# Kernel optimization log

Measured on AMD Instinct MI355X. Metric: run time of the kernel, lower is better.

The kernel has to match this reference:

```python
import math
import jax
import jax.numpy as jnp
from jax import lax
import numpy as np

D_MODEL = 1024
BATCH = 16
SEQ = 4096
DEPTH = 4

CTX_LEN = 256
GRID_W = 64
D_MIX = D_MODEL
GROUP_W = D_MIX // 4
H_A = 4
HKV_A = 2
G_A = H_A // HKV_A
DH_A = GROUP_W // H_A
WINDOW = 128
BLK = 128
HY_W = GROUP_W
HY_ORDER = 2
HY_SHORT = 3
HY_BANDS = 16
HY_EMB = 1 + 2 * HY_BANDS
HY_HID = 64
HY_TARGET = 1e-2
HY_FAST = 0.3
HY_SLOW = 1.5
H_C = 4
DH_C = GROUP_W // H_C
CHUNK_C = 64
H_D = 4
DH_D = GROUP_W // (2 * H_D)
N_EXPERTS = 16
EC_CAPACITY = 2
D_EXPERT = D_MODEL
ROPE_BASE = 10000.0
EPS = 1e-6
NEG = -1e30
IN_SPLITS = (H_A * DH_A, HKV_A * DH_A, HKV_A * DH_A,
             3 * HY_W,
             H_C * DH_C, H_C * DH_C, H_C * DH_C, H_C * DH_C,
             4 * H_C,
             2 * H_D * DH_D, 2 * H_D * DH_D, 2 * H_D * DH_D)
IN_WIDTH = sum(IN_SPLITS)


def _rms(x, g):
    xf = x.astype(jnp.float32)
    y = xf * lax.rsqrt(jnp.mean(xf * xf, axis=-1, keepdims=True) + EPS)
    return y.astype(x.dtype) * g.astype(x.dtype)


def _split_cols(p):
    return jnp.split(p, np.cumsum(IN_SPLITS)[:-1].tolist(), axis=-1)


def _axial_tables(T, dh):
    rows = T // GRID_W
    r = jnp.broadcast_to(jnp.arange(rows, dtype=jnp.float32)[:, None], (rows, GRID_W)).reshape(T)
    col = jnp.broadcast_to(jnp.arange(GRID_W, dtype=jnp.float32)[None, :], (rows, GRID_W)).reshape(T)
    nf = dh // 4
    inv = ROPE_BASE ** (-jnp.arange(nf, dtype=jnp.float32) / nf)
    ang = jnp.stack([r[:, None] * inv, col[:, None] * inv], axis=1)
    return jnp.cos(ang), jnp.sin(ang)


def _rope2d(x, cos, sin):
    nf = x.shape[-1] // 4
    xr = x.reshape(*x.shape[:-1], 2, 2, nf)
    bshape = (x.shape[1],) + (1,) * (x.ndim - 3) + (2, nf)
    c = cos.reshape(bshape).astype(x.dtype)
    s = sin.reshape(bshape).astype(x.dtype)
    a, b = xr[..., 0, :], xr[..., 1, :]
    return jnp.stack([a * c - b * s, b * c + a * s], axis=-2).reshape(x.shape)


def _sink_softmax(s, sink):
    m = jnp.maximum(jnp.max(s, axis=-1, keepdims=True), sink)
    p = jnp.exp(s - m)
    return p / (jnp.sum(p, axis=-1, keepdims=True) + jnp.exp(sink - m))


def _window_gqa(qc, kc, vc, ql, kl, vl, q_gain, k_gain, sink, cos, sin, ctx_out):
    B, T = ql.shape[:2]
    S = kc.shape[1]
    nb = T // BLK
    scale = DH_A ** -0.5
    sink_hg = sink.astype(jnp.float32).reshape(HKV_A, G_A, 1, 1)
    kc = _rms(kc.reshape(B, S, HKV_A, DH_A), k_gain)
    vc = vc.reshape(B, S, HKV_A, DH_A)
    ql = _rope2d(_rms(ql.reshape(B, T, H_A, DH_A), q_gain), cos, sin)
    kl = _rope2d(_rms(kl.reshape(B, T, HKV_A, DH_A), k_gain), cos, sin)
    qb = ql.reshape(B, nb, BLK, HKV_A, G_A, DH_A)

    def windows(t):
        tp = jnp.pad(t, ((0, 0), (BLK, BLK), (0, 0), (0, 0))).reshape(B, nb + 2, BLK, HKV_A, DH_A)
        return jnp.concatenate([tp[:, :-2], tp[:, 1:-1], tp[:, 2:]], axis=2)

    kw = windows(kl)
    vw = windows(vl.reshape(B, T, HKV_A, DH_A))
    kpos = jnp.arange(-BLK, T + BLK).reshape(nb + 2, BLK)
    kpos = jnp.concatenate([kpos[:-2], kpos[1:-1], kpos[2:]], axis=1)
    qpos = jnp.arange(T).reshape(nb, BLK)
    valid = ((jnp.abs(qpos[:, :, None] - kpos[:, None, :]) <= WINDOW)
             & (kpos >= 0)[:, None, :] & (kpos < T)[:, None, :])
    s_loc = jnp.einsum('bnqhgd,bnkhd->bnhgqk', qb, kw).astype(jnp.float32) * scale
    s_loc = jnp.where(valid[None, :, None, None], s_loc, NEG)
    s_ctx = jnp.einsum('bnqhgd,bkhd->bnhgqk', qb, kc).astype(jnp.float32) * scale
    p = _sink_softmax(jnp.concatenate([s_loc, s_ctx], axis=-1), sink_hg).astype(vl.dtype)
    nk = 3 * BLK
    ol = (jnp.einsum('bnhgqk,bnkhd->bnqhgd', p[..., :nk], vw)
          + jnp.einsum('bnhgqk,bkhd->bnqhgd', p[..., nk:], vc)).reshape(B, T, H_A * DH_A)
    oc = None
    if ctx_out:
        qcg = _rms(qc.reshape(B, S, H_A, DH_A), q_gain).reshape(B, S, HKV_A, G_A, DH_A)
        sc = jnp.einsum('bqhgd,bkhd->bhgqk', qcg, kc).astype(jnp.float32) * scale
        pc = _sink_softmax(sc, sink_hg).astype(vc.dtype)
        oc = jnp.einsum('bhgqk,bkhd->bqhgd', pc, vc).reshape(B, S, H_A * DH_A)
    return oc, ol


def _hyena_spectra(L, fw1, fb1, freq, fw2, fb2, fw3):
    f32 = jnp.float32
    t = jnp.linspace(0.0, 1.0, L, dtype=f32)[:, None]
    w = 2.0 * math.pi * jnp.arange(L, dtype=f32)[:, None] / L
    bands = jnp.linspace(1e-4, HY_BANDS - 1, HY_BANDS, dtype=f32)
    z = jnp.concatenate([t, jnp.cos(bands * w), -jnp.sin(bands * w)], axis=-1)
    fr = freq.astype(f32)
    h = jnp.sin(fr * (z @ fw1.astype(f32) + fb1.astype(f32)))
    h = jnp.sin(fr * (h @ fw2.astype(f32) + fb2.astype(f32)))
    h = (h @ fw3.astype(f32)).reshape(L, 2, HY_ORDER, HY_W)
    deltas = jnp.abs(jnp.linspace(math.log(HY_TARGET) / HY_SLOW, math.log(HY_TARGET) / HY_FAST, HY_W, dtype=f32))
    h = h * jnp.exp(-t * deltas)[:, None, None, :]
    two_sided = jnp.concatenate([h[:, 0], jnp.zeros((1, HY_ORDER, HY_W), f32), jnp.flip(h[1:, 1], axis=0)], axis=0)
    two_sided = two_sided * lax.rsqrt(jnp.sum(two_sided * two_sided, axis=0, keepdims=True) + EPS)
    return jnp.fft.rfft(two_sided, axis=0)


def _fftconv(z, spec, bias):
    L = z.shape[1]
    zf = z.astype(jnp.float32)
    y = jnp.fft.irfft(jnp.fft.rfft(zf, n=2 * L, axis=1) * spec, n=2 * L, axis=1)[:, :L]
    return (y + zf * bias.astype(jnp.float32)).astype(z.dtype)


def _hyena_mixer(uc, ul, conv_w, fw1, fb1, freq, fw2, fb2, fw3, bias, ctx_out):
    def run(u):
        L = u.shape[1]
        up = jnp.pad(u, ((0, 0), (1, 1), (0, 0)))
        u = conv_w[0] * up[:, 0:L] + conv_w[1] * up[:, 1:L + 1] + conv_w[2] * up[:, 2:L + 2]
        v, x1, x2 = jnp.split(u, 3, axis=-1)
        spec = _hyena_spectra(L, fw1, fb1, freq, fw2, fb2, fw3)
        z = v
        for n, gate in enumerate((x1, x2)):
            z = gate * _fftconv(z, spec[:, n], bias[n])
        return z
    return (run(uc) if ctx_out else None), run(ul)


def _mlstm_scan(q, k, v, ig, lf, state, emit):
    B, H, T, d = q.shape
    nc = T // CHUNK_C

    def chunks(t):
        return jnp.moveaxis(t.reshape(B, H, nc, CHUNK_C, *t.shape[3:]), 2, 0)

    tril = jnp.tril(jnp.ones((CHUNK_C, CHUNK_C), dtype=bool))

    def step(carry, xs):
        C, n, m = carry
        qc, kc, vc, ic, fc = xs
        b = jnp.cumsum(fc, axis=-1)
        g_end = b[..., -1:] - b + ic
        m_new = jnp.maximum(b[..., -1] + m, jnp.max(g_end, axis=-1))
        w_prev = jnp.exp(b[..., -1] + m - m_new)
        w_tok = jnp.exp(g_end - m_new[..., None])
        C_new = w_prev[..., None, None] * C + jnp.einsum('bhs,bhse,bhsk->bhek', w_tok, vc, kc)
        n_new = w_prev[..., None] * n + jnp.einsum('bhs,bhsk->bhk', w_tok, kc)
        if not emit:
            return (C_new, n_new, m_new), None
        logw = jnp.where(tril, b[..., :, None] - b[..., None, :] + ic[..., None, :], NEG)
        inter = b + m[..., None]
        m_t = jnp.maximum(inter, jnp.max(logw, axis=-1))
        w_in = jnp.exp(inter - m_t)
        s = jnp.einsum('bhtk,bhsk->bhts', qc, kc) * jnp.exp(logw - m_t[..., None])
        num = w_in[..., None] * jnp.einsum('bhek,bhtk->bhte', C, qc) + jnp.einsum('bhts,bhse->bhte', s, vc)
        den = w_in * jnp.einsum('bhk,bhtk->bht', n, qc) + jnp.sum(s, axis=-1)
        h = num / jnp.maximum(jnp.abs(den), jnp.exp(-m_t))[..., None]
        return (C_new, n_new, m_new), h

    carry, hs = lax.scan(step, state, tuple(chunks(t) for t in (q, k, v, ig, lf)))
    if not emit:
        return None, carry
    return jnp.moveaxis(hs, 0, 2).reshape(B, H, T, d), carry


def _mlstm_mixer(pc, pl, b_gate, norm_gain, ctx_out):
    f32 = jnp.float32

    def prep(q, k, v, g):
        B, L = q.shape[:2]

        def heads(t):
            return jnp.swapaxes(t.reshape(B, L, H_C, DH_C), 1, 2).astype(f32)

        gates = jnp.moveaxis(g.reshape(B, L, 4, H_C).astype(f32) + b_gate.astype(f32), 1, -1)
        return heads(q), heads(k) * DH_C ** -0.5, heads(v), gates

    qc, kc, vc, oc_pre, gc = pc
    ql, kl, vl, ol_pre, gl = pl
    Qc, Kc, Vc, Gc = prep(qc, kc, vc, gc)
    Ql, Kl, Vl, Gl = prep(ql, kl, vl, gl)
    B = ql.shape[0]
    s0 = (jnp.zeros((B, H_C, DH_C, DH_C), f32), jnp.zeros((B, H_C, DH_C), f32), jnp.zeros((B, H_C), f32))
    lsig = jax.nn.log_sigmoid

    def flip(t):
        return jnp.flip(t, axis=2)

    hcf, sf = _mlstm_scan(Qc, Kc, Vc, Gc[:, 0], lsig(Gc[:, 2]), s0, ctx_out)
    hlf, _ = _mlstm_scan(Ql, Kl, Vl, Gl[:, 0], lsig(Gl[:, 2]), sf, True)
    hcb, sb = _mlstm_scan(flip(Qc), flip(Kc), flip(Vc), flip(Gc[:, 1]), flip(lsig(Gc[:, 3])), s0, ctx_out)
    hlb, _ = _mlstm_scan(flip(Ql), flip(Kl), flip(Vl), flip(Gl[:, 1]), flip(lsig(Gl[:, 3])), sb, True)

    def out(h, o_pre):
        B_, L = o_pre.shape[:2]
        h = jnp.swapaxes(h, 1, 2)
        o = jax.nn.sigmoid(o_pre.reshape(B_, L, H_C, DH_C).astype(f32))
        return (o * _rms(h, norm_gain)).astype(o_pre.dtype).reshape(B_, L, H_C * DH_C)

    yl = out(hlf + flip(hlb), ol_pre)
    yc = out(hcf + flip(hcb), oc_pre) if ctx_out else None
    return yc, yl


def _diff_attn(qc, kc, vc, ql, kl, vl, q_gain, k_gain, lq1, lk1, lq2, lk2, sub_gain, lam_init, cos, sin, ctx_out):
    B, T = ql.shape[:2]
    S = kc.shape[1]
    nb = T // BLK
    scale = DH_D ** -0.5
    f32 = jnp.float32
    lam = (jnp.exp(jnp.sum(lq1.astype(f32) * lk1.astype(f32)))
           - jnp.exp(jnp.sum(lq2.astype(f32) * lk2.astype(f32))) + lam_init)
    kc = _rms(kc.reshape(B, S, H_D, 2, DH_D), k_gain)
    vc = vc.reshape(B, S, H_D, 2 * DH_D)
    ql = _rope2d(_rms(ql.reshape(B, T, H_D, 2, DH_D), q_gain), cos, sin)
    kl = _rope2d(_rms(kl.reshape(B, T, H_D, 2, DH_D), k_gain), cos, sin)
    k_all = jnp.concatenate([kl, kc], axis=1)
    v_all = jnp.concatenate([vl.reshape(B, T, H_D, 2 * DH_D), vc], axis=1)

    def attend(q, k, v):
        s = jnp.einsum('bqhcd,bkhcd->bhcqk', q, k).astype(f32) * scale
        p = jax.nn.softmax(s, axis=-1)
        a = (p[:, :, 0] - lam * p[:, :, 1]).astype(v.dtype)
        return jnp.einsum('bhqk,bkhe->bqhe', a, v)

    def post(o):
# ... rest of the reference not shown
```

## Files before the change

### kernel.hip

```cpp
#define DUPMASK 0
#include <hip/hip_runtime.h>
#include <stdint.h>
#include <stdio.h>

typedef unsigned short bf16_t;
typedef short bf16x8 __attribute__((ext_vector_type(8)));
typedef short s16x4 __attribute__((ext_vector_type(4)));
typedef float f32x4 __attribute__((ext_vector_type(4)));
typedef float f32x16 __attribute__((ext_vector_type(16)));
typedef unsigned u32x4 __attribute__((ext_vector_type(4)));
typedef unsigned u32x2 __attribute__((ext_vector_type(2)));
#define LAS __attribute__((address_space(3)))

#define NB 16
#define TL 4096
#define TCX 256
#define DM 1024
#define NROWL 65536
#define NROWC 4096
#define NROW 69632
#define PW 2304
#define INW 3088
#define NEXP 16
#define CAPL 512
#define CAPC 32
#define SLOTS_E 8704
#define NSLOT 139264
#define DEPTH 4
#define NTHR 512
#define LDS_BYTES 155648
#define EPSF 1e-6f
#define LOG2E 1.4426950408889634f

// ... 18 lines not shown
constexpr size_t WS_WD    = al256(WS_WGU + (size_t)NEXP * 2048 * DM * 2);
constexpr size_t WS_P     = al256(WS_WD + (size_t)NEXP * DM * DM * 2);
constexpr size_t WS_UT    = al256(WS_P + (size_t)NROW * PW * 2);
constexpr size_t WS_XE    = al256(WS_UT + (size_t)768 * NROW * 2);
constexpr size_t WS_END   = al256(WS_XE + (size_t)NSLOT * DM * 2);
constexpr size_t WS_HID   = WS_P;
constexpr size_t WS_MLA   = WS_XE;
constexpr size_t WS_MLN   = al256(WS_MLA + (size_t)128 * 68 * 4096 * 2);
constexpr size_t WS_YT    = al256(WS_MLN + (size_t)128 * 68 * 64 * 4);
static_assert(WS_YT + (size_t)256 * NROW * 2 <= WS_END, "alias overflow");
static_assert((size_t)NSLOT * DM * 2 <= (size_t)NROW * PW * 2, "hid alias overflow");

struct Params {
    const float* in[34];
    float* out;
    unsigned char* ws;
};
enum { I_X = 0, I_C, I_CTX, I_CCTX, I_WADA, I_BADA, I_N1G, I_N2G, I_WIN, I_BGATE, I_AQN, I_AKN, I_ASINK, I_HYCONV, I_FW1, I_FB1, I_FREQ, I_FW2, I_FB2, I_FW3,
       I_HYBIAS, I_MLNORM, I_DQN, I_DKN, I_LQ1, I_LK1, I_LQ2, I_LK2, I_DSUB, I_WOUT, I_WROUTER, I_WEG, I_WEU, I_WED };

__device__ __forceinline__ int my_tid() { int t = threadIdx.x; asm volatile("" : "+v"(t)); return t; }
#define GAS __attribute__((address_space(1)))
__device__ __forceinline__ unsigned char* launder_ws(unsigned char* q) { GAS unsigned char* g = (GAS unsigned char*)q; asm volatile("" : "+s"(g)); return (unsigned char*)g; }
#define CAS __attribute__((address_space(4)))
__device__ __forceinline__ const float* pin_ptr(int i) { const CAS char* ka = (const CAS char*)__builtin_amdgcn_kernarg_segment_ptr(); asm volatile("" : "+s"(ka));
    const GAS float* g = *(const GAS float* const CAS*)(ka + 8 * i); return (const float*)g; }
#define PIN(i) pin_ptr(i)
#define POUT() ((float*)pin_ptr(34))
__device__ __forceinline__ float bf2f(bf16_t v) { return __uint_as_float((unsigned)v << 16); }
__device__ __forceinline__ bf16_t f2bf(float f) { unsigned u = __float_as_uint(f); u += 0x7fffu + ((u >> 16) & 1u); return (bf16_t)(u >> 16); }
__device__ __forceinline__ unsigned pack_bf16(float lo, float hi) { return (unsigned)f2bf(lo) | ((unsigned)f2bf(hi) << 16); }
__device__ __forceinline__ float bflo(unsigned w) { return __uint_as_float(w << 16); }
__device__ __forceinline__ float bfhi(unsigned w) { return __uint_as_float(w & 0xffff0000u); }
__device__ __forceinline__ float wave_sum(float v) {
#pragma unroll
    for (int o = 32; o >= 1; o >>= 1) v += __shfl_xor(v, o);
    return v;
}
__device__ __forceinline__ float wave_max(float v) {
#pragma unroll
    for (int o = 32; o >= 1; o >>= 1) v = fmaxf(v, __shfl_xor(v, o));
    return v;
}
__device__ __forceinline__ float fast_exp2(float x) { return __builtin_amdgcn_exp2f(x); }
__device__ __forceinline__ float log_sigmoid(float x) { return fminf(x, 0.f) - log1pf(expf(-fabsf(x))); }

#define XB_TMO      128
#define XB_XCNT(j)  (256  + 64 * (j))
#define XB_XSUB(j)  (1280 + 64 * (j))
#define XB_XGEN(j)  (2304 + 64 * (j))
#define XB_TOP      3328
#define XB_TOPGEN   3392
#define XCD_BAR_WORDS 3456
#define XB_SPIN_CAP (1u << 22)

__device__ __forceinline__ unsigned xb_ld(unsigned* p)              { return __hip_atomic_load(p, __ATOMIC_RELAXED, __HIP_MEMORY_SCOPE_AGENT); }
__device__ __forceinline__ unsigned xb_add(unsigned* p, unsigned v) { return __hip_atomic_fetch_add(p, v, __ATOMIC_RELAXED, __HIP_MEMORY_SCOPE_AGENT); }
__device__ __forceinline__ unsigned xb_xcc_id() { return (unsigned)__builtin_amdgcn_s_getreg((3 << 11) | 20) & 0xFu; }
#define XB_SPIN(cond, bar) do { unsigned _sp = 0; while (cond) { __builtin_amdgcn_s_sleep(1); \
    if ((++_sp & 255u) == 0u) { if (xb_ld(&(bar)[XB_TMO])) break; if (_sp > XB_SPIN_CAP) { atomicAdd(&(bar)[XB_TMO], 1u); break; } } } } while (0)

struct XcdBarrier { unsigned* bar; unsigned x; volatile LAS unsigned* st; };

__device__ __forceinline__ XcdBarrier xcd_barrier_post(unsigned* bar, volatile LAS unsigned* st) {
    XcdBarrier b; b.bar = bar; b.x = xb_xcc_id(); b.st = st;
    if (threadIdx.x == 0) (void)xb_add(&bar[XB_XCNT(b.x)], 1u);
    return b;
}
__device__ __forceinline__ void xcd_barrier_complete(unsigned* bar, unsigned x, unsigned& nloc, unsigned& nx) {
    const unsigned G = gridDim.x * gridDim.y * gridDim.z;
    unsigned sum, cnt, mine, sp = 0u;
    for (;;) {
        sum = 0u; cnt = 0u; mine = 0u;
#pragma unroll
        for (unsigned j = 0; j < 16; ++j) { const unsigned c = xb_ld(&bar[XB_XCNT(j)]); sum += c; cnt += (c > 0u) ? 1u : 0u; mine = (j == x) ? c : mine; }
// ... 343 lines not shown
    __device__ __forceinline__ void operator()(const f32x4 (&acc)[2][2][4][2], const Unit& u, int wr, int wc, int fr, int fq) const {
        const float* src; float* dst; const float* gt; int rbase;
        if (u.pm < 256) { src = srcL; dst = dstL; rbase = u.pm * 256; gt = MOD + (size_t)(u.pm >> 4) * 6144 + 2048; }
        else { src = srcC; dst = dstC; rbase = (u.pm - 256) * 256; gt = MOD + (size_t)16 * 6144 + 2048; }
        const int row0 = rbase + wr * 64 + fr, col0 = u.pn * 256 + wc * 32 + 4 * fq;
        f32x4 gv[2][2];
#pragma unroll
        for (int bj = 0; bj < 2; ++bj)
#pragma unroll
            for (int n = 0; n < 2; ++n) gv[bj][n] = *(const f32x4*)(gt + col0 + bj * 128 + n * 16);
#pragma unroll
        for (int ai = 0; ai < 2; ++ai)
#pragma unroll
            for (int m = 0; m < 4; ++m) { const size_t off = (size_t)(row0 + ai * 128 + m * 16) * DM + col0;
#pragma unroll
                for (int bj = 0; bj < 2; ++bj)
#pragma unroll
                    for (int n = 0; n < 2; ++n) { const f32x4 s = *(const f32x4*)(src + off + bj * 128 + n * 16);
                        *(f32x4*)(dst + off + bj * 128 + n * 16) = s + gv[bj][n] * acc[ai][bj][m][n]; } }
    } };

__device__ __forceinline__ f32x16 mma32(const bf16_t* A, int lda, const bf16_t* Bt, int ldb, int K, f32x16 acc, int lane) {
    const int r = lane & 31, h = lane >> 5;
    const bf16_t* ap = A + r * lda + 8 * h; const bf16_t* bp = Bt + r * ldb + 8 * h;
    for (int k = 0; k < K; k += 16) {
        const bf16x8 a = *(const bf16x8*)(ap + k); const bf16x8 b = *(const bf16x8*)(bp + k);
        acc = __builtin_amdgcn_mfma_f32_32x32x16_bf16(a, b, acc, 0, 0, 0);
    }
    return acc;
}
#define CROW(reg, lane) (((reg) & 3) + 8 * ((reg) >> 2) + 4 * ((lane) >> 5))
typedef short v4i16_t __attribute__((ext_vector_type(4)));
__device__ __forceinline__ s16x4 tr_read(const LAS unsigned char* ptr) { return __builtin_bit_cast(s16x4, __builtin_amdgcn_ds_read_tr16_b64_v4i16((LAS v4i16_t*)ptr)); }
__device__ __forceinline__ void transpose_tile(unsigned char* smem, const float* __restrict__ src, int src_ld, int src_col0, int k0, bf16_t* __restrict__ dst, int n0) {
    float* tile = (float*)smem;
    const int t = my_tid();
#pragma unroll
    for (int p = 0; p < 2; ++p) {
        const int j = (t >> 4) + 32 * p;
        const float4 v = *(const float4*)(src + (size_t)(k0 + j) * src_ld + src_col0 + (t & 15) * 4);
        float* d = tile + j * 65 + (t & 15) * 4; d[0] = v.x; d[1] = v.y; d[2] = v.z; d[3] = v.w;
    }
    __syncthreads();
    { const int i = t >> 3, kc = (t & 7) * 8;
      u32x4 w;
      w.x = pack_bf16(tile[(kc + 0) * 65 + i], tile[(kc + 1) * 65 + i]); w.y = pack_bf16(tile[(kc + 2) * 65 + i], tile[(kc + 3) * 65 + i]);
      w.z = pack_bf16(tile[(kc + 4) * 65 + i], tile[(kc + 5) * 65 + i]); w.w = pack_bf16(tile[(kc + 6) * 65 + i], tile[(kc + 7) * 65 + i]);
      *(u32x4*)(dst + (size_t)(n0 + i) * DM + k0 + kc) = w; }
    __syncthreads();
}

template <int PART>
__device__ __forceinline__ void phase_W(const Params& p, int l, unsigned char* smem) {
    unsigned char* ws = launder_ws(p.ws);
    const int tid = my_tid(), G = gridDim.x, bid = blockIdx.x;
    if (PART == 0 && bid == 0) {
        float2* rA = (float2*)(ws + WS_ROPE); float2* rD = rA + 64 * 16;
        for (int idx = tid; idx < 64 * 16; idx += NTHR) { const int pos = idx >> 4, f = idx & 15; const float inv = powf(10000.0f, -(float)f / 16.0f); float sn, cs; sincosf((float)pos * inv, &sn, &cs); rA[idx] = make_float2(cs, sn); }
        for (int idx = tid; idx < 64 * 8; idx += NTHR) { const int pos = idx >> 3, f = idx & 7; const float inv = powf(10000.0f, -(float)f / 8.0f); float sn, cs; sincosf((float)pos * inv, &sn, &cs); rD[idx] = make_float2(cs, sn); }
    }
    if (PART == 0) { int4* inv4 = (int4*)(ws + WS_INV); const int n4 = NROW * 16 / 4;
      for (int i = bid * NTHR + tid; i < n4; i += G * NTHR) inv4[i] = make_int4(-1, -1, -1, -1); }
    const float* w_in = PIN(I_WIN) + (size_t)l * DM * INW;
    const float* w_out = PIN(I_WOUT) + (size_t)l * DM * DM;
    const float* weg = PIN(I_WEG) + (size_t)l * NEXP * DM * DM;
    const float* weu = PIN(I_WEU) + (size_t)l * NEXP * DM * DM;
    const float* wed = PIN(I_WED) + (size_t)l * NEXP * DM * DM;
    bf16_t* WinT = (bf16_t*)(ws + WS_U) + (size_t)NROW * DM;
    bf16_t* WoutT = (bf16_t*)(ws + WS_WOUT);
    bf16_t* WguT = (bf16_t*)(ws + WS_WGU);
    bf16_t* WdT = (bf16_t*)(ws + WS_WD);
    const int N_IN = 768, N_OUT = 256, N_GU = 8192, N_D = 4096, N_ADA = 96, N_HID = 544;
    const int NCVT = N_IN + N_OUT + N_GU + N_D;
    const int total = (PART == 2) ? (N_ADA + N_HID) : (PART == 1 ? NCVT : NCVT + N_ADA + N_HID);
    for (int it = bid; it < total; it += G) {
        int x = (PART == 2) ? it + NCVT : it;
        if (x < N_IN) { const int nt = x >> 4, kt = x & 15, n0 = nt * 64;
            int sc; if (n0 < 512) sc = n0; else if (n0 < 1536) sc = n0 + 768; else if (n0 < 2304) sc = n0 + 784; else sc = n0 - 1792;
            transpose_tile(smem, w_in, INW, sc, kt * 64, WinT, n0); continue; }
        x -= N_IN;
        if (x < N_OUT) { const int nt = x >> 4, kt = x & 15; transpose_tile(smem, w_out, DM, nt * 64, kt * 64, WoutT, nt * 64); continue; }
        x -= N_OUT;
        if (x < N_GU) { const int e = x >> 9, r = x & 511, nt = r >> 4, kt = r & 15, n0 = nt * 64;
            const int j = n0 >> 8, rr = n0 & 255;
            const float* src = (rr < 128 ? weg : weu) + (size_t)e * DM * DM;
            const int sc = j * 128 + (rr & 127);
            transpose_tile(smem, src, DM, sc, kt * 64, WguT + (size_t)e * 2048 * DM, n0); continue; }
        x -= N_GU;
        if (x < N_D) { const int e = x >> 8, r = x & 255, nt = r >> 4, kt = r & 15;
            transpose_tile(smem, wed + (size_t)e * DM * DM, DM, nt * 64, kt * 64, WdT + (size_t)e * DM * DM, nt * 64); continue; }
        x -= N_D;
        if (x < N_ADA) {
            const int n0 = x * 64;
            float* sv = (float*)smem;
            float* red = sv + 17 * 1024;
            const float* c = PIN(I_C); const float* cc = PIN(I_CCTX);
            for (int idx = tid; idx < 17 * 1024; idx += NTHR) { const int r = idx >> 10, k = idx & 1023; const float v = r < 16 ? c[r * 1024 + k] : cc[k]; sv[idx] = v / (1.0f + expf(-v)); }
            __syncthreads();
            const int w = tid >> 6, lane = tid & 63;
            float acc[17];
#pragma unroll
            for (int r = 0; r < 17; ++r) acc[r] = 0.f;
            const float* wa = PIN(I_WADA) + (size_t)l * DM * 6144 + n0 + lane;
#pragma unroll 2
            for (int k = 128 * w; k < 128 * w + 128; ++k) { const float wv = wa[(size_t)k * 6144];
#pragma unroll
                for (int r = 0; r < 17; ++r) acc[r] += sv[r * 1024 + k] * wv; }
#pragma unroll
            for (int r = 0; r < 17; ++r) red[(w * 17 + r) * 64 + lane] = acc[r];
            __syncthreads();
            float* MOD = (float*)(ws + WS_MOD + (size_t)(l & 1) * MOD_BYTES); const float* ba = PIN(I_BADA) + (size_t)l * 6144;
            for (int idx = tid; idx < 17 * 64; idx += NTHR) { const int r = idx >> 6, j = idx & 63; float s = ba[n0 + j];
#pragma unroll
                for (int ww = 0; ww < 8; ++ww) s += red[(ww * 17 + r) * 64 + j];
                MOD[(size_t)r * 6144 + n0 + j] = s; }
            __syncthreads();
            continue; }
        x -= N_ADA;
        {
            const bool isc = x >= 512; const int L = isc ? 256 : 4096; const int lagbase = (isc ? x - 512 : x) * 8;
            float* zf = (float*)smem;
            float* h1s = zf + 8 * 36;
            const int li = tid >> 6, j = tid & 63, lag = lagbase + li;
            if (j < 33) { float v;
// ... 35 lines not shown
    const float* xc = (WHICH == 1 && l == 0) ? PIN(I_CTX) : (const float*)(ws + WS_CTX);
    const int rstride = gridDim.x * 8;
    float4 cur[4];
    { const int row = blockIdx.x * 8 + wave; const float* src = row < NROWL ? xl + (size_t)row * DM : xc + (size_t)(row - NROWL) * DM;
#pragma unroll
      for (int i = 0; i < 4; ++i) cur[i] = *(const float4*)(src + 256 * i + 4 * lane); }
    const int nrows = (WHICH == 2 && l == DEPTH - 1) ? NROWL : NROW;
    for (int row = blockIdx.x * 8 + wave; row < nrows; row += rstride) {
        float4 nxt[4];
        { const int r2 = row + rstride < nrows ? row + rstride : row; const float* s2 = r2 < NROWL ? xl + (size_t)r2 * DM : xc + (size_t)(r2 - NROWL) * DM;
#pragma unroll
          for (int i = 0; i < 4; ++i) nxt[i] = *(const float4*)(s2 + 256 * i + 4 * lane); }
        const float* mod = MOD + (size_t)(row < NROWL ? (row >> 12) : 16) * 6144 + (WHICH == 1 ? 0 : 3072);
        float ss = 0.f;
#pragma unroll
        for (int i = 0; i < 4; ++i) ss += cur[i].x * cur[i].x + cur[i].y * cur[i].y + cur[i].z * cur[i].z + cur[i].w * cur[i].w;
        ss = wave_sum(ss);
        const float inv = rsqrtf(ss * (1.0f / 1024.0f) + EPSF);
        float part[16];
#pragma unroll
        for (int j = 0; j < 16; ++j) part[j] = 0.f;
#pragma unroll
        for (int i = 0; i < 4; ++i) { const int k = 256 * i + 4 * lane;
            const float4 v = cur[i];
            const float4 g = *(const float4*)(gain + k), sh = *(const float4*)(mod + k), sc = *(const float4*)(mod + 1024 + k);
            float4 h; h.x = v.x * inv * g.x * (1.f + sc.x) + sh.x; h.y = v.y * inv * g.y * (1.f + sc.y) + sh.y; h.z = v.z * inv * g.z * (1.f + sc.z) + sh.z; h.w = v.w * inv * g.w * (1.f + sc.w) + sh.w;
            u32x2 w; w.x = pack_bf16(h.x, h.y); w.y = pack_bf16(h.z, h.w);
            *(u32x2*)(U + (size_t)row * DM + k) = w;
#pragma unroll
            for (int j = 0; j < 16; ++j) { const float4 wv = *(const float4*)(Wg + j * 1024 + k); part[j] += h.x * wv.x + h.y * wv.y + h.z * wv.z + h.w * wv.w; }
            asm volatile("" ::: "memory"); }
#pragma unroll
        for (int i = 0; i < 4; ++i) cur[i] = nxt[i];
        float v8[8], v4[4], v2[2], v1;
        { const bool up = (lane & 32) != 0;
#pragma unroll
          for (int j = 0; j < 8; ++j) { const float send = up ? part[j] : part[8 + j], keep = up ? part[8 + j] : part[j]; v8[j] = keep + __shfl_xor(send, 32); } }
        { const bool up = (lane & 16) != 0;
#pragma unroll
          for (int j = 0; j < 4; ++j) { const float send = up ? v8[j] : v8[4 + j], keep = up ? v8[4 + j] : v8[j]; v4[j] = keep + __shfl_xor(send, 16); } }
        { const bool up = (lane & 8) != 0;
#pragma unroll
          for (int j = 0; j < 2; ++j) { const float send = up ? v4[j] : v4[2 + j], keep = up ? v4[2 + j] : v4[j]; v2[j] = keep + __shfl_xor(send, 8); } }
        { const bool up = (lane & 4) != 0; const float send = up ? v2[0] : v2[1], keep = up ? v2[1] : v2[0]; v1 = keep + __shfl_xor(send, 4); }
        v1 += __shfl_xor(v1, 2); v1 += __shfl_xor(v1, 1);
        const int jx = ((lane >> 5) & 1) * 8 + ((lane >> 4) & 1) * 4 + ((lane >> 3) & 1) * 2 + ((lane >> 2) & 1);
        float val = v1;
        if (WHICH == 2) { const float mx = wave_max(v1); const float e = expf(v1 - mx); const float sum = wave_sum(e) * 0.25f; val = e / sum; }
        if ((lane & 3) == 0) outv[(size_t)row * 16 + jx] = val;
    }
    __syncthreads();
}

__device__ __forceinline__ void phase_prep(const Params& p, int l, unsigned char* smem) {
    unsigned char* ws = launder_ws(p.ws);
    const int tid = my_tid(), lane = tid & 63, wave = tid >> 6;
    float2* ropeA = (float2*)smem;
    float2* ropeD = ropeA + 64 * 16;
    for (int idx = tid; idx < 64 * 16; idx += NTHR) { const int pos = idx >> 4, f = idx & 15; const float inv = powf(10000.0f, -(float)f / 16.0f); float s, c; sincosf((float)pos * inv, &s, &c); ropeA[idx] = make_float2(c, s); }
    for (int idx = tid; idx < 64 * 8; idx += NTHR) { const int pos = idx >> 3, f = idx & 7; const float inv = powf(10000.0f, -(float)f / 8.0f); float s, c; sincosf((float)pos * inv, &s, &c); ropeD[idx] = make_float2(c, s); }
    __syncthreads();
    bf16_t* P = (bf16_t*)(ws + WS_P);
    const float* aqn = PIN(I_AQN) + l * 64; const float* akn = PIN(I_AKN) + l * 64;
    const float* dqn = PIN(I_DQN) + l * 32; const float* dkn = PIN(I_DKN) + l * 32;
    const int rstride = gridDim.x * 8;
    const int vecA = min(lane >> 3, 5), chA = lane & 7;
    u32x4 rawA;
    { const int row = blockIdx.x * 8 + wave; const bf16_t* pr = P + (size_t)row * PW; rawA = *(const u32x4*)(pr + vecA * 64 + chA * 8); }
    for (int row = blockIdx.x * 8 + wave; row < NROW; row += rstride) {
        const bool lat = row < NROWL; const int t = row & 4095; const int prow = t >> 6, pcol = t & 63;
        bf16_t* pr = P + (size_t)row * PW;
        u32x4 nxtA;
        { const int r2 = row + rstride < NROW ? row + rstride : row; const bf16_t* p2 = P + (size_t)r2 * PW; nxtA = *(const u32x4*)(p2 + vecA * 64 + chA * 8); }
        {
            const int vec = vecA, ch = chA; const bool act = lane < 48;
            bf16_t* ptr = pr + vec * 64 + ch * 8;
            const u32x4 raw = rawA;
            float x[8]; x[0] = bflo(raw.x); x[1] = bfhi(raw.x); x[2] = bflo(raw.y); x[3] = bfhi(raw.y); x[4] = bflo(raw.z); x[5] = bfhi(raw.z); x[6] = bflo(raw.w); x[7] = bfhi(raw.w);
// ... 95 lines not shown
    }
}

template <bool NEXT>
__device__ __forceinline__ void phase_combine(const Params& p, int l, unsigned char* smem) {
    unsigned char* ws = launder_ws(p.ws);
    const int tid = my_tid(), lane = tid & 63, wave = tid >> 6;
    int* INV = (int*)(ws + WS_INV);
    const bf16_t* YS = (const bf16_t*)(ws + WS_XE);
    const float* MODc = (const float*)(ws + WS_MOD + (size_t)(l & 1) * MOD_BYTES);
    const float* MODn = (const float*)(ws + WS_MOD + (size_t)((l + 1) & 1) * MOD_BYTES);
    float* Wg = (float*)smem;
    bf16_t* U = (bf16_t*)(ws + WS_U); float* GT = (float*)(ws + WS_GATES);
    const float* gain = PIN(I_N1G) + (size_t)(NEXT ? l + 1 : 0) * DM;
    if (NEXT) { for (int idx = tid; idx < 16384; idx += NTHR) { const int k = idx >> 4, j = idx & 15; Wg[j * 1024 + k] = PIN(I_WIN)[(size_t)(l + 1) * DM * INW + (size_t)k * INW + 2304 + j]; }
        __syncthreads(); }
    const int rstride = gridDim.x * 8;
    float* ctxres = (float*)(ws + WS_CTX); float* outp = POUT();
    int myinv; float4 xc4[4];
    { const int row = blockIdx.x * 8 + wave; myinv = INV[(size_t)row * 16 + (lane & 15)];
      const float* x = row < NROWL ? outp + (size_t)row * DM : ctxres + (size_t)(row - NROWL) * DM;
#pragma unroll
      for (int i = 0; i < 4; ++i) xc4[i] = *(const float4*)(x + 256 * i + 4 * lane); }
    const int nrows = NEXT ? NROW : NROWL;
    for (int row = blockIdx.x * 8 + wave; row < nrows; row += rstride) {
        int ninv; float4 xn4[4];
        { const int r2 = row + rstride < nrows ? row + rstride : row; ninv = INV[(size_t)r2 * 16 + (lane & 15)];
          const float* x2 = r2 < NROWL ? outp + (size_t)r2 * DM : ctxres + (size_t)(r2 - NROWL) * DM;
#pragma unroll
          for (int i = 0; i < 4; ++i) xn4[i] = *(const float4*)(x2 + 256 * i + 4 * lane); }
        float acc[16];
#pragma unroll
        for (int j = 0; j < 16; ++j) acc[j] = 0.f;
        for (int e = 0; e < 16; ++e) { const int s = __shfl(myinv, e);
            if (s >= 0) {
#pragma unroll
                for (int i = 0; i < 4; ++i) { const u32x2 w = *(const u32x2*)(YS + (size_t)s * DM + 256 * i + 4 * lane);
                    acc[4 * i + 0] += bflo(w.x); acc[4 * i + 1] += bfhi(w.x); acc[4 * i + 2] += bflo(w.y); acc[4 * i + 3] += bfhi(w.y); } } }
        if (lane < 16) INV[(size_t)row * 16 + lane] = -1;
        float* x = row < NROWL ? outp + (size_t)row * DM : ctxres + (size_t)(row - NROWL) * DM;
        const int mrow = row < NROWL ? (row >> 12) : 16;
        const float* gt = MODc + (size_t)mrow * 6144 + 5120;
        float ss = 0.f;
#pragma unroll
        for (int i = 0; i < 4; ++i) { const int k = 256 * i + 4 * lane;
            float4 xv = xc4[i]; const float4 g = *(const float4*)(gt + k);
            xv.x += g.x * acc[4 * i + 0]; xv.y += g.y * acc[4 * i + 1]; xv.z += g.z * acc[4 * i + 2]; xv.w += g.w * acc[4 * i + 3];
            *(float4*)(x + k) = xv;
            acc[4 * i + 0] = xv.x; acc[4 * i + 1] = xv.y; acc[4 * i + 2] = xv.z; acc[4 * i + 3] = xv.w;
            ss += xv.x * xv.x + xv.y * xv.y + xv.z * xv.z + xv.w * xv.w; }
        myinv = ninv;
#pragma unroll
        for (int i = 0; i < 4; ++i) xc4[i] = xn4[i];
        if (NEXT) {
            ss = wave_sum(ss);
            const float inv = rsqrtf(ss * (1.0f / 1024.0f) + EPSF);
            const float* mod = MODn + (size_t)mrow * 6144;
            float part[16];
#pragma unroll
            for (int j = 0; j < 16; ++j) part[j] = 0.f;
#pragma unroll
            for (int i = 0; i < 4; ++i) { const int k = 256 * i + 4 * lane;
                const float4 g = *(const float4*)(gain + k), sh = *(const float4*)(mod + k), sc = *(const float4*)(mod + 1024 + k);
                float4 h; h.x = acc[4 * i + 0] * inv * g.x * (1.f + sc.x) + sh.x; h.y = acc[4 * i + 1] * inv * g.y * (1.f + sc.y) + sh.y; h.z = acc[4 * i + 2] * inv * g.z * (1.f + sc.z) + sh.z; h.w = acc[4 * i + 3] * inv * g.w * (1.f + sc.w) + sh.w;
                u32x2 w; w.x = pack_bf16(h.x, h.y); w.y = pack_bf16(h.z, h.w);
                *(u32x2*)(U + (size_t)row * DM + k) = w;
#pragma unroll
                for (int j = 0; j < 16; ++j) { const float4 wv = *(const float4*)(Wg + j * 1024 + k); part[j] += h.x * wv.x + h.y * wv.y + h.z * wv.z + h.w * wv.w; }
                asm volatile("" ::: "memory"); }
            float v8[8], v4[4], v2[2], v1;
            { const bool up = (lane & 32) != 0;
#pragma unroll
              for (int j = 0; j < 8; ++j) { const float send = up ? part[j] : part[8 + j], keep = up ? part[8 + j] : part[j]; v8[j] = keep + __shfl_xor(send, 32); } }
            { const bool up = (lane & 16) != 0;
#pragma unroll
              for (int j = 0; j < 4; ++j) { const float send = up ? v8[j] : v8[4 + j], keep = up ? v8[4 + j] : v8[j]; v4[j] = keep + __shfl_xor(send, 16); } }
            { const bool up = (lane & 8) != 0;
#pragma unroll
              for (int j = 0; j < 2; ++j) { const float send = up ? v4[j] : v4[2 + j], keep = up ? v4[2 + j] : v4[j]; v2[j] = keep + __shfl_xor(send, 8); } }
            { const bool up = (lane & 4) != 0; const float send = up ? v2[0] : v2[1], keep = up ? v2[1] : v2[0]; v1 = keep + __shfl_xor(send, 4); }
            v1 += __shfl_xor(v1, 2); v1 += __shfl_xor(v1, 1);
            const int jx = ((lane >> 5) & 1) * 8 + ((lane >> 4) & 1) * 4 + ((lane >> 3) & 1) * 2 + ((lane >> 2) & 1);
            if ((lane & 3) == 0) GT[(size_t)row * 16 + jx] = v1;
        }
    }
    __syncthreads();
}
struct AttnItem { int qrow0, qpos0, qcol, kcol, vcol, ycol; int nt0, krow0, kpos0, masked; int nt1, krow1; float M2, sink2, lam, postscale; const float* subgain; };
#define FA_LD 72

template <int NC>
__device__ __forceinline__ void fattn_item(const bf16_t* __restrict__ P, bf16_t* __restrict__ Y, const AttnItem& it, unsigned char* smem) {
    constexpr int KS = (NC == 2) ? 2 : 4;
    const int tid = my_tid(), lane = tid & 63, w = tid >> 6, h = lane >> 5, lq = lane & 31;
    bf16_t* Kb = (bf16_t*)smem;
    bf16_t* Vb = Kb + 2 * 64 * FA_LD;
    const LAS unsigned char* vlds = (const LAS unsigned char*)(smem) + 2 * 64 * FA_LD * 2;
    bf16x8 qf[NC][KS];
    { const bf16_t* qp = P + (size_t)(it.qrow0 + 32 * w + lq) * PW + it.qcol + 8 * h;
#pragma unroll
      for (int c = 0; c < NC; ++c)
#pragma unroll
          for (int s = 0; s < KS; ++s) qf[c][s] = *(const bf16x8*)(qp + 32 * c + 16 * s); }
    f32x16 O[NC][2]; float lsum[NC];
#pragma unroll
    for (int c = 0; c < NC; ++c) { lsum[c] = 0.f;
#pragma unroll
        for (int dt = 0; dt < 2; ++dt)
#pragma unroll
            for (int r = 0; r < 16; ++r) O[c][dt][r] = 0.f; }
    const int ntot = it.nt0 + it.nt1;
    const int ldkey = tid >> 3, ldch = tid & 7;
    const int vlane = ((4 * h + ((lane & 15) >> 2)) * FA_LD + 16 * ((lane >> 4) & 1) + 4 * (lane & 3)) * 2;
    u32x4 kreg, vreg;
// ... 748 lines not shown
```

Baseline: 14.35 ms.

## Use DPP/permlane wave reductions, prefetch weight transpose tiles, and batch expert gathers

Replaces the shuffle-based wave sum/max and the 16-way transpose reduction with DPP, permlane32/16 swap and readlane primitives, which avoids the LDS-backed bpermute traffic of __shfl_xor. The weight-transpose phase now loads the next tile's global data into registers before storing the current tile, overlapping global latency with the LDS transpose. The expert-combine step walks only the set bits of a ballot mask and issues the first two expert row loads together, so memory accesses overlap and empty slots are skipped. These are several unrelated micro-optimisations, and the DPP/permlane paths depend on exact lane-mapping correctness.

```diff
diff --git a/kernel.hip b/kernel.hip
--- a/kernel.hip
+++ b/kernel.hip
@@ -1,4 +1,3 @@
-#define DUPMASK 0
 #include <hip/hip_runtime.h>
 #include <stdint.h>
 #include <stdio.h>
@@ -83,15 +82,34 @@
 __device__ __forceinline__ unsigned pack_bf16(float lo, float hi) { return (unsigned)f2bf(lo) | ((unsigned)f2bf(hi) << 16); }
 __device__ __forceinline__ float bflo(unsigned w) { return __uint_as_float(w << 16); }
 __device__ __forceinline__ float bfhi(unsigned w) { return __uint_as_float(w & 0xffff0000u); }
+template <int CTRL> __device__ __forceinline__ float dpp_get(float v) { return __int_as_float(__builtin_amdgcn_update_dpp(0, __float_as_int(v), CTRL, 0xf, 0xf, true)); }
+#define DPP_XOR1 0xB1
+#define DPP_XOR2 0x4E
+#define DPP_HMIRROR 0x141
+#define DPP_MIRROR 0x140
+#define DPP_ROR8 0x128
 __device__ __forceinline__ float wave_sum(float v) {
-#pragma unroll
-    for (int o = 32; o >= 1; o >>= 1) v += __shfl_xor(v, o);
-    return v;
+    v += dpp_get<DPP_XOR1>(v); v += dpp_get<DPP_XOR2>(v); v += dpp_get<DPP_HMIRROR>(v); v += dpp_get<DPP_MIRROR>(v);
+    const int iv = __float_as_int(v);
+    return (__int_as_float(__builtin_amdgcn_readlane(iv, 0)) + __int_as_float(__builtin_amdgcn_readlane(iv, 16))) + (__int_as_float(__builtin_amdgcn_readlane(iv, 32)) + __int_as_float(__builtin_amdgcn_readlane(iv, 48)));
 }
 __device__ __forceinline__ float wave_max(float v) {
-#pragma unroll
-    for (int o = 32; o >= 1; o >>= 1) v = fmaxf(v, __shfl_xor(v, o));
-    return v;
+    v = fmaxf(v, dpp_get<DPP_XOR1>(v)); v = fmaxf(v, dpp_get<DPP_XOR2>(v)); v = fmaxf(v, dpp_get<DPP_HMIRROR>(v)); v = fmaxf(v, dpp_get<DPP_MIRROR>(v));
+    const int iv = __float_as_int(v);
+    return fmaxf(fmaxf(__int_as_float(__builtin_amdgcn_readlane(iv, 0)), __int_as_float(__builtin_amdgcn_readlane(iv, 16))), fmaxf(__int_as_float(__builtin_amdgcn_readlane(iv, 32)), __int_as_float(__builtin_amdgcn_readlane(iv, 48))));
+}
+__device__ __forceinline__ float reduce16_transpose(const float (&part)[16], int lane) {
+    float v8[8], v4[4], v2[2], v1;
+#pragma unroll
+    for (int j = 0; j < 8; ++j) { const auto r = __builtin_amdgcn_permlane32_swap(__float_as_uint(part[j]), __float_as_uint(part[8 + j]), false, false); v8[j] = __uint_as_float(r[0]) + __uint_as_float(r[1]); }
+#pragma unroll
+    for (int j = 0; j < 4; ++j) { const auto r = __builtin_amdgcn_permlane16_swap(__float_as_uint(v8[j]), __float_as_uint(v8[4 + j]), false, false); v4[j] = __uint_as_float(r[0]) + __uint_as_float(r[1]); }
+    { const bool up = (lane & 8) != 0;
+#pragma unroll
+      for (int j = 0; j < 2; ++j) { const float send = up ? v4[j] : v4[2 + j], keep = up ? v4[2 + j] : v4[j]; v2[j] = keep + dpp_get<DPP_ROR8>(send); } }
+    { const bool up = (lane & 4) != 0; const float send = up ? v2[0] : v2[1], keep = up ? v2[1] : v2[0]; v1 = keep + dpp_get<DPP_HMIRROR>(send); }
+    v1 += dpp_get<DPP_XOR2>(v1); v1 += dpp_get<DPP_XOR1>(v1);
+    return v1;
 }
 __device__ __forceinline__ float fast_exp2(float x) { return __builtin_amdgcn_exp2f(x); }
 __device__ __forceinline__ float log_sigmoid(float x) { return fminf(x, 0.f) - log1pf(expf(-fabsf(x))); }
@@ -501,21 +519,21 @@
 #define CROW(reg, lane) (((reg) & 3) + 8 * ((reg) >> 2) + 4 * ((lane) >> 5))
 typedef short v4i16_t __attribute__((ext_vector_type(4)));
 __device__ __forceinline__ s16x4 tr_read(const LAS unsigned char* ptr) { return __builtin_bit_cast(s16x4, __builtin_amdgcn_ds_read_tr16_b64_v4i16((LAS v4i16_t*)ptr)); }
-__device__ __forceinline__ void transpose_tile(unsigned char* smem, const float* __restrict__ src, int src_ld, int src_col0, int k0, bf16_t* __restrict__ dst, int n0) {
+struct TrDesc { const float* src; bf16_t* dst; int src_ld, src_col0, k0, n0; };
+__device__ __forceinline__ void tr_load(const TrDesc& d, int t, float4 (&v)[2]) {
+#pragma unroll
+    for (int p = 0; p < 2; ++p) { const int j = (t >> 4) + 32 * p; v[p] = *(const float4*)(d.src + (size_t)(d.k0 + j) * d.src_ld + d.src_col0 + (t & 15) * 4); }
+}
+__device__ __forceinline__ void tr_store(unsigned char* smem, const TrDesc& d, int t, const float4 (&v)[2]) {
     float* tile = (float*)smem;
-    const int t = my_tid();
-#pragma unroll
-    for (int p = 0; p < 2; ++p) {
-        const int j = (t >> 4) + 32 * p;
-        const float4 v = *(const float4*)(src + (size_t)(k0 + j) * src_ld + src_col0 + (t & 15) * 4);
-        float* d = tile + j * 65 + (t & 15) * 4; d[0] = v.x; d[1] = v.y; d[2] = v.z; d[3] = v.w;
-    }
+#pragma unroll
+    for (int p = 0; p < 2; ++p) { const int j = (t >> 4) + 32 * p; float* q = tile + j * 65 + (t & 15) * 4; q[0] = v[p].x; q[1] = v[p].y; q[2] = v[p].z; q[3] = v[p].w; }
     __syncthreads();
     { const int i = t >> 3, kc = (t & 7) * 8;
       u32x4 w;
       w.x = pack_bf16(tile[(kc + 0) * 65 + i], tile[(kc + 1) * 65 + i]); w.y = pack_bf16(tile[(kc + 2) * 65 + i], tile[(kc + 3) * 65 + i]);
       w.z = pack_bf16(tile[(kc + 4) * 65 + i], tile[(kc + 5) * 65 + i]); w.w = pack_bf16(tile[(kc + 6) * 65 + i], tile[(kc + 7) * 65 + i]);
-      *(u32x4*)(dst + (size_t)(n0 + i) * DM + k0 + kc) = w; }
+      *(u32x4*)(d.dst + (size_t)(d.n0 + i) * DM + d.k0 + kc) = w; }
     __syncthreads();
 }
 
@@ -541,24 +559,33 @@
     bf16_t* WdT = (bf16_t*)(ws + WS_WD);
     const int N_IN = 768, N_OUT = 256, N_GU = 8192, N_D = 4096, N_ADA = 96, N_HID = 544;
     const int NCVT = N_IN + N_OUT + N_GU + N_D;
-    const int total = (PART == 2) ? (N_ADA + N_HID) : (PART == 1 ? NCVT : NCVT + N_ADA + N_HID);
-    for (int it = bid; it < total; it += G) {
-        int x = (PART == 2) ? it + NCVT : it;
+    auto tr_desc = [&](int x, TrDesc& d) {
         if (x < N_IN) { const int nt = x >> 4, kt = x & 15, n0 = nt * 64;
             int sc; if (n0 < 512) sc = n0; else if (n0 < 1536) sc = n0 + 768; else if (n0 < 2304) sc = n0 + 784; else sc = n0 - 1792;
-            transpose_tile(smem, w_in, INW, sc, kt * 64, WinT, n0); continue; }
+            d.src = w_in; d.src_ld = INW; d.src_col0 = sc; d.k0 = kt * 64; d.dst = WinT; d.n0 = n0; return; }
         x -= N_IN;
-        if (x < N_OUT) { const int nt = x >> 4, kt = x & 15; transpose_tile(smem, w_out, DM, nt * 64, kt * 64, WoutT, nt * 64); continue; }
+        if (x < N_OUT) { const int nt = x >> 4, kt = x & 15; d.src = w_out; d.src_ld = DM; d.src_col0 = nt * 64; d.k0 = kt * 64; d.dst = WoutT; d.n0 = nt * 64; return; }
         x -= N_OUT;
         if (x < N_GU) { const int e = x >> 9, r = x & 511, nt = r >> 4, kt = r & 15, n0 = nt * 64;
             const int j = n0 >> 8, rr = n0 & 255;
-            const float* src = (rr < 128 ? weg : weu) + (size_t)e * DM * DM;
-            const int sc = j * 128 + (rr & 127);
-            transpose_tile(smem, src, DM, sc, kt * 64, WguT + (size_t)e * 2048 * DM, n0); continue; }
+            d.src = (rr < 128 ? weg : weu) + (size_t)e * DM * DM; d.src_ld = DM; d.src_col0 = j * 128 + (rr & 127); d.k0 = kt * 64; d.dst = WguT + (size_t)e * 2048 * DM; d.n0 = n0; return; }
         x -= N_GU;
-        if (x < N_D) { const int e = x >> 8, r = x & 255, nt = r >> 4, kt = r & 15;
-            transpose_tile(smem, wed + (size_t)e * DM * DM, DM, nt * 64, kt * 64, WdT + (size_t)e * DM * DM, nt * 64); continue; }
-        x -= N_D;
+        { const int e = x >> 8, r = x & 255, nt = r >> 4, kt = r & 15;
+          d.src = wed + (size_t)e * DM * DM; d.src_ld = DM; d.src_col0 = nt * 64; d.k0 = kt * 64; d.dst = WdT + (size_t)e * DM * DM; d.n0 = nt * 64; }
+    };
+    if (PART != 2) {
+        TrDesc cur, nxt; float4 va[2], vb[2];
+        if (bid < NCVT) { tr_desc(bid, cur); tr_load(cur, tid, va); }
+        for (int it = bid; it < NCVT; it += G) {
+            const bool more = it + G < NCVT;
+            if (more) { tr_desc(it + G, nxt); tr_load(nxt, tid, vb); }
+            tr_store(smem, cur, tid, va);
+            if (more) { cur = nxt; va[0] = vb[0]; va[1] = vb[1]; }
+        }
+    }
+    const int total = (PART == 1) ? 0 : (N_ADA + N_HID);
+    for (int it = bid; it < total; it += G) {
+        int x = it;
         if (x < N_ADA) {
             const int n0 = x * 64;
             float* sv = (float*)smem;
@@ -660,18 +687,7 @@
             asm volatile("" ::: "memory"); }
 #pragma unroll
         for (int i = 0; i < 4; ++i) cur[i] = nxt[i];
-        float v8[8], v4[4], v2[2], v1;
-        { const bool up = (lane & 32) != 0;
-#pragma unroll
-          for (int j = 0; j < 8; ++j) { const float send = up ? part[j] : part[8 + j], keep = up ? part[8 + j] : part[j]; v8[j] = keep + __shfl_xor(send, 32); } }
-        { const bool up = (lane & 16) != 0;
-#pragma unroll
-          for (int j = 0; j < 4; ++j) { const float send = up ? v8[j] : v8[4 + j], keep = up ? v8[4 + j] : v8[j]; v4[j] = keep + __shfl_xor(send, 16); } }
-        { const bool up = (lane & 8) != 0;
-#pragma unroll
-          for (int j = 0; j < 2; ++j) { const float send = up ? v4[j] : v4[2 + j], keep = up ? v4[2 + j] : v4[j]; v2[j] = keep + __shfl_xor(send, 8); } }
-        { const bool up = (lane & 4) != 0; const float send = up ? v2[0] : v2[1], keep = up ? v2[1] : v2[0]; v1 = keep + __shfl_xor(send, 4); }
-        v1 += __shfl_xor(v1, 2); v1 += __shfl_xor(v1, 1);
+        float v1 = reduce16_transpose(part, lane);
         const int jx = ((lane >> 5) & 1) * 8 + ((lane >> 4) & 1) * 4 + ((lane >> 3) & 1) * 2 + ((lane >> 2) & 1);
         float val = v1;
         if (WHICH == 2) { const float mx = wave_max(v1); const float e = expf(v1 - mx); const float sum = wave_sum(e) * 0.25f; val = e / sum; }
@@ -833,11 +849,26 @@
         float acc[16];
 #pragma unroll
         for (int j = 0; j < 16; ++j) acc[j] = 0.f;
-        for (int e = 0; e < 16; ++e) { const int s = __shfl(myinv, e);
-            if (s >= 0) {
-#pragma unroll
-                for (int i = 0; i < 4; ++i) { const u32x2 w = *(const u32x2*)(YS + (size_t)s * DM + 256 * i + 4 * lane);
-                    acc[4 * i + 0] += bflo(w.x); acc[4 * i + 1] += bfhi(w.x); acc[4 * i + 2] += bflo(w.y); acc[4 * i + 3] += bfhi(w.y); } } }
+        {
+            unsigned msk = (unsigned)(__ballot(myinv >= 0 && lane < 16)) & 0xffffu;
+            if (msk) {
+                const int e0 = __ffs(msk) - 1; msk &= msk - 1;
+                const int s0 = __shfl(myinv, e0);
+                const bool two = msk != 0u; int s1 = s0;
+                if (two) { const int e1 = __ffs(msk) - 1; msk &= msk - 1; s1 = __shfl(myinv, e1); }
+                u32x2 w0[4], w1[4];
+#pragma unroll
+                for (int i = 0; i < 4; ++i) { w0[i] = *(const u32x2*)(YS + (size_t)s0 * DM + 256 * i + 4 * lane); w1[i] = *(const u32x2*)(YS + (size_t)s1 * DM + 256 * i + 4 * lane); }
+                const float f1 = two ? 1.0f : 0.0f;
+#pragma unroll
+                for (int i = 0; i < 4; ++i) { acc[4 * i + 0] = bflo(w0[i].x) + f1 * bflo(w1[i].x); acc[4 * i + 1] = bfhi(w0[i].x) + f1 * bfhi(w1[i].x);
+                    acc[4 * i + 2] = bflo(w0[i].y) + f1 * bflo(w1[i].y); acc[4 * i + 3] = bfhi(w0[i].y) + f1 * bfhi(w1[i].y); }
+                while (msk) { const int e = __ffs(msk) - 1; msk &= msk - 1; const int s = __shfl(myinv, e);
+#pragma unroll
+                    for (int i = 0; i < 4; ++i) { const u32x2 w = *(const u32x2*)(YS + (size_t)s * DM + 256 * i + 4 * lane);
+                        acc[4 * i + 0] += bflo(w.x); acc[4 * i + 1] += bfhi(w.x); acc[4 * i + 2] += bflo(w.y); acc[4 * i + 3] += bfhi(w.y); } }
+            }
+        }
         if (lane < 16) INV[(size_t)row * 16 + lane] = -1;
         float* x = row < NROWL ? outp + (size_t)row * DM : ctxres + (size_t)(row - NROWL) * DM;
         const int mrow = row < NROWL ? (row >> 12) : 16;
@@ -869,18 +900,7 @@
 #pragma unroll
                 for (int j = 0; j < 16; ++j) { const float4 wv = *(const float4*)(Wg + j * 1024 + k); part[j] += h.x * wv.x + h.y * wv.y + h.z * wv.z + h.w * wv.w; }
                 asm volatile("" ::: "memory"); }
-            float v8[8], v4[4], v2[2], v1;
-            { const bool up = (lane & 32) != 0;
-#pragma unroll
-              for (int j = 0; j < 8; ++j) { const float send = up ? part[j] : part[8 + j], keep = up ? part[8 + j] : part[j]; v8[j] = keep + __shfl_xor(send, 32); } }
-            { const bool up = (lane & 16) != 0;
-#pragma unroll
-              for (int j = 0; j < 4; ++j) { const float send = up ? v8[j] : v8[4 + j], keep = up ? v8[4 + j] : v8[j]; v4[j] = keep + __shfl_xor(send, 16); } }
-            { const bool up = (lane & 8) != 0;
-#pragma unroll
-              for (int j = 0; j < 2; ++j) { const float send = up ? v4[j] : v4[2 + j], keep = up ? v4[2 + j] : v4[j]; v2[j] = keep + __shfl_xor(send, 8); } }
-            { const bool up = (lane & 4) != 0; const float send = up ? v2[0] : v2[1], keep = up ? v2[1] : v2[0]; v1 = keep + __shfl_xor(send, 4); }
-            v1 += __shfl_xor(v1, 2); v1 += __shfl_xor(v1, 1);
+            const float v1 = reduce16_transpose(part, lane);
             const int jx = ((lane >> 5) & 1) * 8 + ((lane >> 4) & 1) * 4 + ((lane >> 3) & 1) * 2 + ((lane >> 2) & 1);
             if ((lane & 3) == 0) GT[(size_t)row * 16 + jx] = v1;
         }
```

After: 13.93 ms. -2.9%, faster.
